# Kernel tuning notes

Measured on AMD Instinct MI355X. Metric: run time of the kernel, lower is better.

The kernel has to match this reference:

```python
"""Hybrid diffusion / flow-matching backbone layer over latent tokens (parallel head groups).

Inputs:
  x      (BATCH, SEQ, D_MODEL)     noisy latent tokens, flattened grid: row = t // GRID_W, col = t % GRID_W
  c      (BATCH, D_MODEL)          per-sample conditioning vector (timestep + pooled condition)
  ctx    (BATCH, CTX_LEN, D_MODEL) context token sequence (un-noised prefix of the same trunk, no grid)
  c_ctx  (D_MODEL,)                learned constant conditioning vector for context tokens
  + per-layer parameters stacked along a leading DEPTH axis.
Output:
  (BATCH, SEQ, D_MODEL) latent stream after DEPTH layers and a final RMSNorm.

Per layer:
  adaLN (shift, scale, gate) x 2 from SiLU(c) (latents) or SiLU(c_ctx) (context) via one linear map;
  RMSNorm -> modulate -> one combined input projection whose columns are split between
    mixer A: 2-D neighbourhood attention (16 heads x 128), learned per-head 2-D relative position bias,
             latent queries attend in one softmax to their clamped min(8,ROWS) x 16 grid window plus all
             context keys; context queries attend to context keys only;
    mixer B: chunked spatial gating unit (gMLP): u * (W_s v + b) over chunks of 128 positions, 4 channel
             groups each with its own bidirectional 128x128 W_s; context and latents are separate sequences;
  per-group RMSNorm, concatenation, one output projection, gated residual;
  RMSNorm -> modulate -> squared-ReLU MLP (4 * D_MODEL), gated residual.
"""
import jax, jax.numpy as jnp
from jax import lax

D_MODEL = 4096
BATCH = 4
SEQ = 4096
DEPTH = 1

GRID_W = 64
CTX_LEN = 256
NA_HEADS = 16
HEAD_DIM = 128
D_NA = NA_HEADS * HEAD_DIM
NA_KH_MAX = 8
NA_KW = 16
D_SGU = D_MODEL - D_NA
SGU_GROUPS = 4
SGU_GROUP_DIM = D_SGU // SGU_GROUPS
SGU_CHUNK = 128
D_IN = 3 * D_NA + 2 * D_SGU
D_FF = 4 * D_MODEL
N_MOD = 6
NORM_EPS = 1e-6


def rmsnorm(x, w):
    xf = x.astype(jnp.float32)
    y = xf * lax.rsqrt(jnp.mean(xf * xf, axis=-1, keepdims=True) + NORM_EPS)
    return (y * w.astype(jnp.float32)).astype(x.dtype)


def adaln(cvec, w_ada, b_ada):
    m = (jax.nn.silu(cvec) @ w_ada + b_ada)[..., None, :]
    return jnp.split(m, N_MOD, axis=-1)


def modulate(h, shift, scale):
    return h * (1 + scale) + shift


def split_proj(proj):
    return jnp.split(proj, [D_NA, 2 * D_NA, 3 * D_NA, 3 * D_NA + D_SGU], axis=-1)


def to_heads(t):
    b, l, _ = t.shape
    return t.reshape(b, l, NA_HEADS, HEAD_DIM)


def neighbourhood_attention(q, k, v, k_ctx, v_ctx, rpb):
    """q, k, v: (B, S, H, dh) latent; k_ctx, v_ctx: (B, C, H, dh); rpb: (H, 2*KH_MAX-1, 2*KW-1)."""
    b, s, h, dh = q.shape
    rows = s // GRID_W
    kh = min(NA_KH_MAX, rows)
    scale = dh ** -0.5
    qg = (q * scale).reshape(b, rows, GRID_W, h, dh)
    kg = k.reshape(b, rows, GRID_W, h, dh)
    vg = v.reshape(b, rows, GRID_W, h, dh)
    cols = jnp.arange(GRID_W)
    col_start = jnp.clip(cols - NA_KW // 2, 0, GRID_W - NA_KW)
    key_cols = col_start[:, None] + jnp.arange(NA_KW)[None, :]
    col_off = key_cols - cols[:, None] + (NA_KW - 1)
    n_win = kh * NA_KW

    def row_block(r):
        r0 = jnp.clip(r - kh // 2, 0, rows - kh)
        q_r = lax.dynamic_index_in_dim(qg, r, axis=1, keepdims=False)
        k_rows = lax.dynamic_slice_in_dim(kg, r0, kh, axis=1)
        v_rows = lax.dynamic_slice_in_dim(vg, r0, kh, axis=1)
        k_win = k_rows[:, :, key_cols]
        v_win = v_rows[:, :, key_cols]
        s_win = jnp.einsum('bqhd,biqjhd->bhqij', q_r, k_win)
        row_off = r0 + jnp.arange(kh) - r + (NA_KH_MAX - 1)
        bias = rpb[:, row_off][:, :, col_off]
        s_win = s_win + jnp.transpose(bias, (0, 2, 1, 3))[None]
        s_ctx = jnp.einsum('bqhd,bchd->bhqc', q_r, k_ctx)
        scores = jnp.concatenate([s_win.reshape(b, h, GRID_W, n_win), s_ctx], axis=-1)
        p = jax.nn.softmax(scores.astype(jnp.float32), axis=-1).astype(v.dtype)
        p_win = p[..., :n_win].reshape(b, h, GRID_W, kh, NA_KW)
        p_ctx = p[..., n_win:]
        return (jnp.einsum('bhqij,biqjhd->bqhd', p_win, v_win)
                + jnp.einsum('bhqc,bchd->bqhd', p_ctx, v_ctx))

    out = lax.map(row_block, jnp.arange(rows))
    return jnp.transpose(out, (1, 0, 2, 3, 4)).reshape(b, s, h * dh)


def context_attention(q, k, v):
    """Context queries attend to all context keys (no position). q, k, v: (B, C, H, dh)."""
    b, l, h, dh = q.shape
    s = jnp.einsum('bqhd,bkhd->bhqk', q * dh ** -0.5, k)
    p = jax.nn.softmax(s.astype(jnp.float32), axis=-1).astype(v.dtype)
    return jnp.einsum('bhqk,bkhd->bqhd', p, v).reshape(b, l, h * dh)


def spatial_gating(u, g, w_s, b_s, norm_w):
    """gMLP spatial gating over chunks of SGU_CHUNK positions. u, g: (B, L, D_SGU) (post-GELU)."""
    b, l, _ = u.shape
    gn = rmsnorm(g, norm_w).reshape(b, l // SGU_CHUNK, SGU_CHUNK, SGU_GROUPS, SGU_GROUP_DIM)
    mixed = jnp.einsum('gpq,bnqgc->bnpgc', w_s, gn) + jnp.transpose(b_s)[None, None, :, :, None]
    return u * mixed.reshape(b, l, D_SGU)


def merge_groups(o_na, o_sgu, gn_na, gn_sgu, w_out):
    return jnp.concatenate([rmsnorm(o_na, gn_na), rmsnorm(o_sgu, gn_sgu)], axis=-1) @ w_out


def squared_relu_mlp(h, w1, w2):
    return jnp.square(jax.nn.relu(h @ w1)) @ w2


def setup_inputs(seed: int = 0) -> dict:
    key = jax.random.key(seed)
    ks = jax.random.split(key, 20)
    f32 = jnp.float32
    nrm = lambda k, shape, s: jax.random.normal(k, shape, f32) * s
    gain = lambda k, shape: 1.0 + 0.01 * jax.random.normal(k, shape, f32)
    return {
        "x": nrm(ks[0], (BATCH, SEQ, D_MODEL), 1.0),
        "c": nrm(ks[1], (BATCH, D_MODEL), 1.0),
        "ctx": nrm(ks[2], (BATCH, CTX_LEN, D_MODEL), 1.0),
        "c_ctx": nrm(ks[3], (D_MODEL,), 1.0),
        "w_ada": nrm(ks[4], (DEPTH, D_MODEL, N_MOD * D_MODEL), D_MODEL ** -0.5),
        "b_ada": nrm(ks[5], (DEPTH, N_MOD * D_MODEL), 0.01),
        "norm1_w": gain(ks[6], (DEPTH, D_MODEL)),
        "w_in": nrm(ks[7], (DEPTH, D_MODEL, D_IN), D_MODEL ** -0.5),
        "rpb": nrm(ks[8], (DEPTH, NA_HEADS, 2 * NA_KH_MAX - 1, 2 * NA_KW - 1), 0.1),
        "sgu_norm_w": gain(ks[9], (DEPTH, D_SGU)),
        "sgu_w": nrm(ks[10], (DEPTH, SGU_GROUPS, SGU_CHUNK, SGU_CHUNK), SGU_CHUNK ** -0.5),
        "sgu_b": gain(ks[11], (DEPTH, SGU_GROUPS, SGU_CHUNK)),
        "grp_norm_na": gain(ks[12], (DEPTH, D_NA)),
        "grp_norm_sgu": gain(ks[13], (DEPTH, D_SGU)),
        "w_out": nrm(ks[14], (DEPTH, D_MODEL, D_MODEL), D_MODEL ** -0.5),
        "norm2_w": gain(ks[15], (DEPTH, D_MODEL)),
        "w_ff1": nrm(ks[16], (DEPTH, D_MODEL, D_FF), D_MODEL ** -0.5),
        "w_ff2": nrm(ks[17], (DEPTH, D_FF, D_MODEL), D_FF ** -0.5),
        "final_norm_w": gain(ks[18], (D_MODEL,)),
    }


def reference(x, c, ctx, c_ctx, w_ada, b_ada, norm1_w, w_in, rpb, sgu_norm_w, sgu_w, sgu_b,
              grp_norm_na, grp_norm_sgu, w_out, norm2_w, w_ff1, w_ff2, final_norm_w):
    for l in range(DEPTH):
        last = l == DEPTH - 1
        sh1, sc1, g1, sh2, sc2, g2 = adaln(c, w_ada[l], b_ada[l])
        csh1, csc1, cg1, csh2, csc2, cg2 = adaln(c_ctx, w_ada[l], b_ada[l])

        h = modulate(rmsnorm(x, norm1_w[l]), sh1, sc1)
        hc = modulate(rmsnorm(ctx, norm1_w[l]), csh1, csc1)
        q, k, v, u, gt = split_proj(h @ w_in[l])
        if last:
            kc, vc = jnp.split(hc @ w_in[l][:, D_NA:3 * D_NA], 2, axis=-1)
        else:
            qc, kc, vc, uc, gc = split_proj(hc @ w_in[l])
        kc_h, vc_h = to_heads(kc), to_heads(vc)
        o_na = neighbourhood_attention(to_heads(q), to_heads(k), to_heads(v), kc_h, vc_h, rpb[l])
        o_sgu = spatial_gating(jax.nn.gelu(u), jax.nn.gelu(gt), sgu_w[l], sgu_b[l], sgu_norm_w[l])
        x = x + g1 * merge_groups(o_na, o_sgu, grp_norm_na[l], grp_norm_sgu[l], w_out[l])

        h2 = modulate(rmsnorm(x, norm2_w[l]), sh2, sc2)
        x = x + g2 * squared_relu_mlp(h2, w_ff1[l], w_ff2[l])

        if not last:
            oc_na = context_attention(to_heads(qc), kc_h, vc_h)
            oc_sgu = spatial_gating(jax.nn.gelu(uc), jax.nn.gelu(gc), sgu_w[l], sgu_b[l], sgu_norm_w[l])
            ctx = ctx + cg1 * merge_groups(oc_na, oc_sgu, grp_norm_na[l], grp_norm_sgu[l], w_out[l])
            hc2 = modulate(rmsnorm(ctx, norm2_w[l]), csh2, csc2)
            ctx = ctx + cg2 * squared_relu_mlp(hc2, w_ff1[l], w_ff2[l])

    return rmsnorm(x, final_norm_w)
```

## Files before the change

### kernel.hip

```cpp
#include <hip/hip_runtime.h>
#include <cstdio>
#include <cstdint>
namespace pg8 {
#define PG8_LAS __attribute__((address_space(3)))
typedef unsigned short bf16_t;
typedef short bf16x8 __attribute__((ext_vector_type(8)));
typedef float f32x4 __attribute__((ext_vector_type(4)));
typedef unsigned u32x4 __attribute__((ext_vector_type(4)));
constexpr int BM = 256, BK = 64, HALF = 128, HTB = HALF * BK * 2  , STAGE_BYTES = 8 * HTB, NXCD = 8, WGM = 8;

__host__ __device__ __forceinline__ int lds_byte(int r, int c) { const int st = (r >> 4) * 2 + (c >> 5), rr = r & 15, cc = c & 31, ob = rr * 64 + cc * 2; return st * 1024 + (ob ^ (((ob >> 9) & 1) << 5)); }
__host__ __device__ __forceinline__ void stage_rc(int b, int& R, int& C) { const int st = b / 1024, sb = b % 1024, swz = sb ^ (((sb >> 9) & 1) << 5); R = (st >> 1) * 16 + swz / 64; C = (st & 1) * 32 + (swz % 64) / 2; }
__host__ __device__ __forceinline__ int perm32(int rho) { const int n = rho >> 4, i = rho & 15; return 8 * (i >> 2) + 4 * n + (i & 3); }

struct Unit { int pm, pn; };
struct Gemm { const bf16_t* A; const bf16_t* Bt; int M, N, K; };

__device__ __forceinline__ void std_map(int wgid, int nM, int nN, Unit& u) {
    const int nwg = nM * nN;
    { const int q = nwg / NXCD, r = nwg % NXCD, xcd = wgid % NXCD, off = wgid / NXCD; wgid = (xcd < r ? xcd * (q + 1) : r * (q + 1) + (xcd - r) * q) + off; }
    const int nig = WGM * nN, gid = wgid / nig, fm = gid * WGM, gsz = (nM - fm) < WGM ? (nM - fm) : WGM;
    u.pm = fm + ((wgid % nig) % gsz); u.pn = (wgid % nig) / gsz;
}
struct StdOrder {
// ... 161 lines not shown
            PG8_WAIT_L(8); PG8_BAR; PG8_WAIT_L(0); PG8_MMA(0, 0, At, B0); PG8_BAR; PG8_SCHED;
            PG8_LDB(B1, 0, 1); PG8_STAGE(PG8_SB(0, 0), b2, voffB);
            PG8_BAR; PG8_WAIT_L(0); PG8_MMA(0, 1, At, B1); PG8_BAR;
            PG8_LDA(At, 0, 1); PG8_STAGE(PG8_SA(0, 0), a2, voffA);
            PG8_BAR; PG8_WAIT_L(0); PG8_MMA(1, 0, At, B0); PG8_BAR; PG8_SCHED;
            PG8_STAGE(PG8_SB(0, 1), b2 + hstep, voffB);
            PG8_WAIT_V(6); PG8_BAR; PG8_MMA(1, 1, At, B1); PG8_BAR;
            PG8_LDB(B0, 1, 0); PG8_SCHED; PG8_LDA(At, 1, 0); PG8_STAGE(PG8_SA(0, 1), a2 + hstep, voffA);
            PG8_WAIT_L(8); PG8_BAR; PG8_WAIT_L(0); PG8_MMA(0, 0, At, B0); PG8_BAR; PG8_SCHED;
            PG8_LDB(B1, 1, 1); PG8_STAGE(PG8_SB(1, 0), b3, voffB);
            PG8_BAR; PG8_WAIT_L(0); PG8_MMA(0, 1, At, B1); PG8_BAR;
            PG8_LDA(At, 1, 1); PG8_STAGE(PG8_SA(1, 0), a3, voffA);
            PG8_BAR; PG8_WAIT_L(0); PG8_MMA(1, 0, At, B0); PG8_BAR; PG8_SCHED;
            PG8_STAGE(PG8_SB(1, 1), b3 + hstep, voffB);
            PG8_WAIT_V(6); PG8_BAR; PG8_MMA(1, 1, At, B1); PG8_BAR;
            }
        }
        if constexpr (ALIGN_EPI) { if (wr == 0) PG8_BAR; }
        if constexpr (!Epi::AFTER_DRAIN) { E(acc, cur, wr, wc, fr, fq); S.done(cur); }
        if (!has_next) break;
#pragma unroll
        for (int a = 0; a < 2; ++a)
#pragma unroll
            for (int b = 0; b < 2; ++b)
#pragma unroll
                for (int m = 0; m < 4; ++m)
#pragma unroll
                    for (int n = 0; n < 2; ++n) acc[a][b][m][n] = (f32x4){0.f, 0.f, 0.f, 0.f};
        cur = nxt; cA = nA; cB = nB; ++ui;
        if constexpr (ALIGN_EPI) { if (wr == 1) PG8_BAR; }
    }
    PG8_WAIT_V(0);
    if constexpr (!ALIGN_EPI) { if (wr == 0) PG8_BAR; }
    PG8_BAR;
    if constexpr (Epi::AFTER_DRAIN) { E.fused(acc, cur, wr, wc, fr, fq, lds, wid, lane); S.done(cur); }
#undef PG8_SA
#undef PG8_SB
#undef PG8_STAGE
#undef PG8_LDA
#undef PG8_LDB
#undef PG8_MMA
#undef PG8_WAIT_V
#undef PG8_WAIT_L
#undef PG8_BAR
#undef PG8_SCHED
}
}

constexpr int NWAVES = 8;
#ifndef MK_N_LAUNCHES
#define MK_N_LAUNCHES 1
#endif
constexpr int N_PHASES = 10;
constexpr int D = 4096, BATCH = 4, SEQ = 4096, GW = 64, CTX = 256;
constexpr int NH = 16, HD = 128, DNA = 2048, DSGU = 2048, DIN = 10240, DFF = 16384, NMODC = 6 * D;
constexpr int M = BATCH * SEQ, MC = BATCH * CTX, MA = M + MC;
constexpr float EPS = 1e-6f;
constexpr float LOG2E = 1.4426950408889634f;
constexpr int ADA_KS = 16, ADA_STRIPS = NMODC / 256;

constexpr size_t MiB = 1u << 20;
constexpr size_t WS_CTL = 0, CTL_ZERO_BYTES = 1 * MiB;
constexpr size_t WS_MODF = 1 * MiB;
constexpr size_t WS_PART = 2 * MiB;
constexpr size_t WS_SSNA = 10 * MiB;
constexpr size_t WS_SSSG = 11 * MiB;
constexpr size_t WS_WIN = 16 * MiB;
constexpr size_t WS_WOUT = 96 * MiB;
constexpr size_t WS_WFF1 = 128 * MiB;
constexpr size_t WS_WFF2 = 256 * MiB;
constexpr size_t WS_A1 = 384 * MiB;
constexpr size_t WS_SLOT = 68 * MiB;
constexpr size_t WS_Q = 520 * MiB;
constexpr size_t WS_K = WS_Q + 1 * WS_SLOT;
constexpr size_t WS_VT = WS_Q + 2 * WS_SLOT;
constexpr size_t WS_U = WS_Q + 3 * WS_SLOT;
constexpr size_t WS_GT = WS_Q + 4 * WS_SLOT;
constexpr size_t WS_A2 = WS_Q + 5 * WS_SLOT;
constexpr size_t WS_H = 520 * MiB;
constexpr size_t WS_END = 1032 * MiB;
static_assert(WS_A1 + (size_t)MA * D * 2 <= WS_Q && WS_K + (size_t)MA * DNA * 2 <= WS_VT && WS_VT + (size_t)DNA * MA * 2 <= WS_U && WS_GT + (size_t)DSGU * M * 2 <= WS_A2 && WS_A2 + (size_t)M * D * 2 <= WS_END && WS_H + (size_t)M * DFF * 2 <= WS_END, "d_ws map");
constexpr int CW_BAR = 4096;

constexpr int RING_OFF = 0, RING_BYTES = 131072;
constexpr int LDSCTL_OFF = RING_BYTES, MISC_OFF = LDSCTL_OFF + 320;
constexpr int LDS_BYTES = 147456;

#define GAS __attribute__((address_space(1)))
#define LAS __attribute__((address_space(3)))
typedef unsigned short bf16;
typedef unsigned v4u __attribute__((ext_vector_type(4)));
typedef unsigned v2u __attribute__((ext_vector_type(2)));
typedef float f32x4 __attribute__((ext_vector_type(4)));
typedef short bf16x8 __attribute__((ext_vector_type(8)));
typedef GAS unsigned gu32;
#define RLX_AGENT __ATOMIC_RELAXED, __HIP_MEMORY_SCOPE_AGENT
#define LDS_WAIT() asm volatile("s_waitcnt lgkmcnt(0)" ::: "memory")
#define VM_WAIT() asm volatile("s_waitcnt vmcnt(0)" ::: "memory")
__device__ __forceinline__ unsigned pk2(float lo, float hi) { return pg8::cvt_pk_bf16(lo, hi); }
__device__ __forceinline__ float bf_lo(unsigned w) { return __builtin_bit_cast(float, w << 16); }
__device__ __forceinline__ float bf_hi(unsigned w) { return __builtin_bit_cast(float, w & 0xffff0000u); }

#define XB_TMO      128
#define XB_XCNT(j)  (256  + 64 * (j))
#define XB_XSUB(j)  (1280 + 64 * (j))
#define XB_XGEN(j)  (2304 + 64 * (j))
#define XB_TOP      3328
#define XB_TOPGEN   3392
#define XCD_BAR_WORDS 3456
#define XB_SPIN_CAP (1u << 18)

__device__ __forceinline__ unsigned xb_ld(unsigned* p)              { return __hip_atomic_load(p, __ATOMIC_RELAXED, __HIP_MEMORY_SCOPE_AGENT); }
__device__ __forceinline__ unsigned xb_add(unsigned* p, unsigned v) { return __hip_atomic_fetch_add(p, v, __ATOMIC_RELAXED, __HIP_MEMORY_SCOPE_AGENT); }
__device__ __forceinline__ unsigned xb_xcc_id() { return (unsigned)__builtin_amdgcn_s_getreg((3 << 11) | 20) & 0xFu; }
#define XB_SPIN(cond, bar) do { unsigned _sp = 0; while (cond) { __builtin_amdgcn_s_sleep(1); \
    if ((++_sp & 255u) == 0u) { if (xb_ld(&(bar)[XB_TMO])) break; if (_sp > XB_SPIN_CAP) { atomicAdd(&(bar)[XB_TMO], 1u); break; } } } } while (0)

struct XcdBarrier {
    unsigned* bar; unsigned x;
    volatile LAS unsigned* st;
};

__device__ __forceinline__ XcdBarrier xcd_barrier_post(unsigned* bar, volatile LAS unsigned* st) {
    XcdBarrier b; b.bar = bar; b.x = xb_xcc_id(); b.st = st;
    if (threadIdx.x == 0) (void)xb_add(&bar[XB_XCNT(b.x)], 1u);
    return b;
}
__device__ __forceinline__ void xcd_barrier_complete(unsigned* bar, unsigned x, unsigned& nloc, unsigned& nx) {
    const unsigned G = gridDim.x * gridDim.y * gridDim.z;
    unsigned sum, cnt, mine, sp = 0u;
    for (;;) {
        sum = 0u; cnt = 0u; mine = 0u;
#pragma unroll
        for (unsigned j = 0; j < 16; ++j) { const unsigned c = xb_ld(&bar[XB_XCNT(j)]); sum += c; cnt += (c > 0u) ? 1u : 0u; mine = (j == x) ? c : mine; }
        if (sum == G) break;
        __builtin_amdgcn_s_sleep(1);
        if ((++sp & 255u) == 0u) { if (xb_ld(&bar[XB_TMO])) break; if (sp > XB_SPIN_CAP) { atomicAdd(&bar[XB_TMO], 1u); break; } }
    }
// ... 106 lines not shown
        const f32x4 o = v[j] * rstd * w4 * (s4 + 1.0f) + h4;
        v2u pk; pk.x = pk2(o.x, o.y); pk.y = pk2(o.z, o.w);
        *(v2u*)(orow + col) = pk; }
}
__device__ __forceinline__ void p1_rows(Frame& F) {
    LAS float* modL = (LAS float*)(F.lds + RING_OFF);
    const int bx = (int)blockIdx.x, b = bx >> 6;
    for (int i = F.tid; i < 2 * D; i += NWAVES * 64) { float s0 = F.b_ada[i], s1 = s0;
#pragma unroll 4
        for (int sp = 0; sp < ADA_KS; ++sp) { s0 += F.part[(size_t)(sp * 5 + b) * NMODC + i]; s1 += F.part[(size_t)(sp * 5 + 4) * NMODC + i]; }
        modL[i] = s0; modL[2 * D + i] = s1; }
    if (F.tid < 480) { const int idx = bx * 480 + F.tid, r = idx / NMODC, j = idx % NMODC; float s = F.b_ada[j];
#pragma unroll 4
        for (int sp = 0; sp < ADA_KS; ++sp) s += F.part[(size_t)(sp * 5 + r) * NMODC + j];
        F.modf[idx] = s; }
    __syncthreads();
    for (int rr = F.wave; rr < 64; rr += NWAVES) { const int row = 64 * bx + rr;
        row_norm_mod<const LAS float*>(F.x + (size_t)row * D, F.norm1_w, modL, modL + D, F.A1 + (size_t)row * D, F.lane); }
    if (F.wave < 4) { const int row = 4 * bx + F.wave;
        row_norm_mod<const LAS float*>(F.ctx + (size_t)row * D, F.norm1_w, modL + 2 * D, modL + 3 * D, F.A1 + (size_t)(M + row) * D, F.lane); }
}
__device__ __forceinline__ void p4_grpnorm(Frame& F) {
    const int gw = (int)blockIdx.x * NWAVES + F.wave, NGW = F.G * NWAVES;
    for (int m = gw; m < M; m += NGW) {
        float sa = 0.f, sg = 0.f;
#pragma unroll
        for (int i = 0; i < 4; ++i) { const f32x4 t = *(const f32x4*)(F.ssna + (size_t)m * 16 + 4 * i); sa += (t.x + t.y) + (t.z + t.w); }
        { const f32x4 t = *(const f32x4*)(F.sssg + (size_t)m * 4); sg = (t.x + t.y) + (t.z + t.w); }
        const float rna = rsqrtf(sa * (1.0f / DNA) + EPS), rsg = rsqrtf(sg * (1.0f / DSGU) + EPS);
        v4u* p = (v4u*)(F.A2 + (size_t)m * D) + F.lane;
#pragma unroll
        for (int j = 0; j < 8; ++j) { v4u w = p[64 * j]; const float r = (j < 4) ? rna : rsg;
            w.x = pk2(bf_lo(w.x) * r, bf_hi(w.x) * r); w.y = pk2(bf_lo(w.y) * r, bf_hi(w.y) * r); w.z = pk2(bf_lo(w.z) * r, bf_hi(w.z) * r); w.w = pk2(bf_lo(w.w) * r, bf_hi(w.w) * r);
            p[64 * j] = w; }
    }
}
__device__ __forceinline__ void p6_rows(Frame& F) {
    const int gw = (int)blockIdx.x * NWAVES + F.wave, NGW = F.G * NWAVES;
    for (int m = gw; m < M; m += NGW) { const float* mf = F.modf + (size_t)(m >> 12) * NMODC;
        row_norm_mod<const float*>(F.out + (size_t)m * D, F.norm2_w, mf + 3 * D, mf + 4 * D, F.A1 + (size_t)m * D, F.lane); }
}
__device__ __forceinline__ void p9_final(Frame& F) {
    const int gw = (int)blockIdx.x * NWAVES + F.wave, NGW = F.G * NWAVES;
    for (int m = gw; m < M; m += NGW) {
        f32x4* xr = (f32x4*)(F.out + (size_t)m * D) + F.lane;
        f32x4 v[16]; float ss = 0.f;
#pragma unroll
        for (int j = 0; j < 16; ++j) { v[j] = xr[64 * j]; ss += (v[j].x * v[j].x + v[j].y * v[j].y) + (v[j].z * v[j].z + v[j].w * v[j].w); }
        const float rstd = rsqrtf(wave_sum(ss) * (1.0f / D) + EPS);
#pragma unroll
        for (int j = 0; j < 16; ++j) xr[64 * j] = v[j] * rstd * ld4(F.fnw + 4 * F.lane + 256 * j);
    }
}
__device__ __forceinline__ void sgu_unit(Frame& F, int b, int n, int grp) {
    const int lane = F.lane, w = F.wave, l15 = lane & 15, g = lane >> 4;
    const int tok0 = b * SEQ + n * 128, cbase = grp * 512;
    LAS float* part = (LAS float*)(F.lds + RING_OFF);
    LAS float* rgs = part + 16 * 128;
    {
        const int hp = lane >> 5, t4 = 4 * (lane & 31);
        float a0 = 0.f, a1 = 0.f, a2 = 0.f, a3 = 0.f;
        const bf16* gp = F.GT + (size_t)(256 * w + hp) * M + tok0 + t4;
#pragma unroll 16
        for (int cc = 0; cc < 128; ++cc) { const v2u v = *(const v2u*)(gp + (size_t)(2 * cc) * M);
            const float f0 = bf_lo(v.x), f1 = bf_hi(v.x), f2 = bf_lo(v.y), f3 = bf_hi(v.y); a0 += f0 * f0; a1 += f1 * f1; a2 += f2 * f2; a3 += f3 * f3; }
        *(LAS f32x4*)(part + (w * 2 + hp) * 128 + t4) = (f32x4){a0, a1, a2, a3};
    }
    __syncthreads();
    if (F.tid < 128) { float s = 0.f;
#pragma unroll
        for (int i = 0; i < 16; ++i) s += part[i * 128 + F.tid];
        rgs[F.tid] = rsqrtf(s * (1.0f / DSGU) + EPS); }
    __syncthreads();
    const int p = 16 * w + l15, token = tok0 + p;
    bf16x8 wf[4];
#pragma unroll
    for (int ks = 0; ks < 4; ++ks) { const int q0 = ks * 32 + 8 * g; const float* wp = F.sgu_w + (size_t)(grp * 128 + p) * 128 + q0;
        const f32x4 w0 = *(const f32x4*)wp, w1 = *(const f32x4*)(wp + 4); const f32x4 r0 = *(const LAS f32x4*)(rgs + q0), r1 = *(const LAS f32x4*)(rgs + q0 + 4);
        v4u pk; pk.x = pk2(w0.x * r0.x, w0.y * r0.y); pk.y = pk2(w0.z * r0.z, w0.w * r0.w); pk.z = pk2(w1.x * r1.x, w1.y * r1.y); pk.w = pk2(w1.z * r1.z, w1.w * r1.w);
        wf[ks] = __builtin_bit_cast(bf16x8, pk); }
    const float bias = F.sgu_b[grp * 128 + p];
    float ssq = 0.f;
#pragma unroll 2
    for (int ct = 0; ct < 32; ++ct) {
        f32x4 d = (f32x4){0.f, 0.f, 0.f, 0.f};
        const bf16* gp = F.GT + (size_t)(cbase + 16 * ct + l15) * M + tok0 + 8 * g;
#pragma unroll
        for (int ks = 0; ks < 4; ++ks) { const bf16x8 gf = *(const bf16x8*)(gp + ks * 32); d = __builtin_amdgcn_mfma_f32_16x16x32_bf16(gf, wf[ks], d, 0, 0, 0); }
        const int ch = cbase + 16 * ct + 4 * g;
        const f32x4 nw = *(const f32x4*)(F.sgu_norm_w + ch);
        const v2u uu = *(const v2u*)(F.UB + (size_t)token * DSGU + ch);
        const float o0 = bf_lo(uu.x) * (nw.x * d[0] + bias), o1 = bf_hi(uu.x) * (nw.y * d[1] + bias), o2 = bf_lo(uu.y) * (nw.z * d[2] + bias), o3 = bf_hi(uu.y) * (nw.w * d[3] + bias);
        ssq += (o0 * o0 + o1 * o1) + (o2 * o2 + o3 * o3);
        v2u pk; pk.x = pk2(o0, o1); pk.y = pk2(o2, o3);
        *(v2u*)(F.A2 + (size_t)token * D + DNA + ch) = pk;
    }
    ssq += __shfl_xor(ssq, 16); ssq += __shfl_xor(ssq, 32);
    if (g == 0) F.sssg[(size_t)token * 4 + grp] = ssq;
    __syncthreads();
}
__device__ __forceinline__ void attn_unit(Frame& F, int b, int h, int r, int j) {
    const int lane = F.lane, q = lane & 15, g = lane >> 4;
    const int qcol = 16 * j + q, qtok = b * SEQ + r * GW + qcol;
    int r0 = r - 4; r0 = r0 < 0 ? 0 : (r0 > 56 ? 56 : r0);
    int cs = qcol - 8; cs = cs < 0 ? 0 : (cs > 48 ? 48 : cs);
    const int band0 = (j == 0) ? 0 : (j == 1 ? 8 : (j == 2 ? 24 : 32));
    bf16x8 qf[4];
#pragma unroll
    for (int ds = 0; ds < 4; ++ds) qf[ds] = *(const bf16x8*)(F.QB + (size_t)qtok * DNA + h * HD + ds * 32 + 8 * g);
    f32x4 o[8];
#pragma unroll
    for (int dt = 0; dt < 8; ++dt) o[dt] = (f32x4){0.f, 0.f, 0.f, 0.f};
    float mrun = -1e30f, lrun = 0.f;
    const bf16* kbase = F.KB + (size_t)q * DNA + h * HD + 8 * g;
    const bf16* vbase = F.VT + (size_t)(h * HD + q) * MA + 4 * g;
    for (int step = 0; step < 16; ++step) {
        const bool win = step < 8;
        const int T0 = win ? (b * SEQ + (r0 + step) * GW + band0) : (M + b * CTX + (step - 8) * 32);
        f32x4 s[2];
#pragma unroll
        for (int tt = 0; tt < 2; ++tt) { s[tt] = (f32x4){0.f, 0.f, 0.f, 0.f};
#pragma unroll
            for (int ds = 0; ds < 4; ++ds) { const bf16x8 kf = *(const bf16x8*)(kbase + (size_t)(T0 + 16 * tt) * DNA + ds * 32); s[tt] = __builtin_amdgcn_mfma_f32_16x16x32_bf16(kf, qf[ds], s[tt], 0, 0, 0); } }
        if (win) { const float* bp = F.rpb + (size_t)(h * 15 + (r0 + step - r + 7)) * 31;
#pragma unroll
            for (int tt = 0; tt < 2; ++tt)
#pragma unroll
                for (int rg = 0; rg < 4; ++rg) { const int kc = band0 + 16 * tt + 4 * g + rg; const bool valid = (kc >= cs) && (kc < cs + 16);
                    int co = kc - qcol + 15; co = co < 0 ? 0 : (co > 30 ? 30 : co);
                    const float bias = bp[co] * LOG2E; s[tt][rg] = valid ? s[tt][rg] + bias : -1e30f; } }
        float mx = fmaxf(fmaxf(fmaxf(s[0][0], s[0][1]), fmaxf(s[0][2], s[0][3])), fmaxf(fmaxf(s[1][0], s[1][1]), fmaxf(s[1][2], s[1][3])));
        mx = fmaxf(mx, __shfl_xor(mx, 16)); mx = fmaxf(mx, __shfl_xor(mx, 32));
        const float mn = fmaxf(mrun, mx), alpha = __builtin_amdgcn_exp2f(mrun - mn); mrun = mn;
        float ps = 0.f;
#pragma unroll
        for (int tt = 0; tt < 2; ++tt)
#pragma unroll
            for (int rg = 0; rg < 4; ++rg) { s[tt][rg] = __builtin_amdgcn_exp2f(s[tt][rg] - mn); ps += s[tt][rg]; }
        lrun = lrun * alpha + ps;
#pragma unroll
        for (int dt = 0; dt < 8; ++dt) o[dt] *= alpha;
        v4u pk; pk.x = pk2(s[0][0], s[0][1]); pk.y = pk2(s[0][2], s[0][3]); pk.z = pk2(s[1][0], s[1][1]); pk.w = pk2(s[1][2], s[1][3]);
        const bf16x8 pf = __builtin_bit_cast(bf16x8, pk);
#pragma unroll
        for (int dt = 0; dt < 8; ++dt) { const bf16* vp = vbase + (size_t)(dt * 16) * MA + T0;
            v4u vv; const v2u lo = *(const v2u*)vp, hi = *(const v2u*)(vp + 16); vv.x = lo.x; vv.y = lo.y; vv.z = hi.x; vv.w = hi.y;
            o[dt] = __builtin_amdgcn_mfma_f32_16x16x32_bf16(__builtin_bit_cast(bf16x8, vv), pf, o[dt], 0, 0, 0); }
    }
    lrun += __shfl_xor(lrun, 16); lrun += __shfl_xor(lrun, 32);
    const float inv = 1.0f / lrun; float ssq = 0.f;
    bf16* op = F.A2 + (size_t)qtok * D + h * HD + 4 * g;
#pragma unroll
    for (int dt = 0; dt < 8; ++dt) { const f32x4 v = o[dt] * inv; ssq += (v.x * v.x + v.y * v.y) + (v.z * v.z + v.w * v.w);
        v2u pk; pk.x = pk2(v.x, v.y); pk.y = pk2(v.z, v.w); *(v2u*)(op + dt * 16) = pk; }
    ssq += __shfl_xor(ssq, 16); ssq += __shfl_xor(ssq, 32);
    if (g == 0) F.ssna[(size_t)qtok * 16 + h] = ssq;
}
__device__ __forceinline__ void p3_mixers(Frame& F) {
    for (int uid = (int)blockIdx.x; uid < BATCH * 32 * 4; uid += F.G) sgu_unit(F, uid >> 7, (uid >> 2) & 31, uid & 3);
    const int gw = (int)blockIdx.x * NWAVES + F.wave, NGW = F.G * NWAVES;
    for (int uid = gw; uid < BATCH * NH * GW * 4; uid += NGW) attn_unit(F, uid >> 12, (uid >> 8) & 15, (uid >> 2) & 63, uid & 3);
}

struct Args { const float* in[19]; float* out; unsigned char* ws; int ph_lo, ph_hi; };
__global__ void __launch_bounds__(NWAVES * 64, 2) mk_fwd(Args args) {
    extern __shared__ __attribute__((aligned(16))) unsigned char lds[];
    Frame F;
    F.lds = (LAS unsigned char*)lds;
    F.MISC = (volatile LAS unsigned*)(F.lds + MISC_OFF);
    F.tid = threadIdx.x; F.lane = F.tid & 63; F.wave = __builtin_amdgcn_readfirstlane(F.tid >> 6);
    F.G = gridDim.x;
    unsigned char* ws = args.ws;
    F.ctl = (gu32*)(ws + WS_CTL);
    F.x = args.in[0]; F.c = args.in[1]; F.ctx = args.in[2]; F.cctx = args.in[3]; F.w_ada = args.in[4]; F.b_ada = args.in[5]; F.norm1_w = args.in[6]; F.w_in = args.in[7]; F.rpb = args.in[8];
    F.sgu_norm_w = args.in[9]; F.sgu_w = args.in[10]; F.sgu_b = args.in[11]; F.gna = args.in[12]; F.gsgu = args.in[13]; F.w_out = args.in[14]; F.norm2_w = args.in[15];
    F.w_ff1 = args.in[16]; F.w_ff2 = args.in[17]; F.fnw = args.in[18]; F.out = args.out;
    F.modf = (float*)(ws + WS_MODF); F.part = (float*)(ws + WS_PART); F.ssna = (float*)(ws + WS_SSNA); F.sssg = (float*)(ws + WS_SSSG);
    F.Wt_in = (bf16*)(ws + WS_WIN); F.Wt_out = (bf16*)(ws + WS_WOUT); F.Wt_ff1 = (bf16*)(ws + WS_WFF1); F.Wt_ff2 = (bf16*)(ws + WS_WFF2);
    F.A1 = (bf16*)(ws + WS_A1); F.QB = (bf16*)(ws + WS_Q); F.KB = (bf16*)(ws + WS_K); F.VT = (bf16*)(ws + WS_VT); F.UB = (bf16*)(ws + WS_U); F.GT = (bf16*)(ws + WS_GT);
    F.A2 = (bf16*)(ws + WS_A2); F.HB = (bf16*)(ws + WS_H);
    for (int u = F.tid; u < (LDS_BYTES - LDSCTL_OFF) / 4; u += NWAVES * 64) ((LAS unsigned*)(F.lds + LDSCTL_OFF))[u] = 0u;
    __syncthreads();
    XcdBarrier bar; bar.bar = (unsigned*)(F.ctl + CW_BAR); bar.x = 0; bar.st = nullptr;
    if (MK_N_LAUNCHES == 1) bar = xcd_barrier_post((unsigned*)(F.ctl + CW_BAR), F.MISC + 8);
    const int lo = args.ph_lo, hi = args.ph_hi;
#define IN(k) (lo <= (k) && (k) < hi)
#define SEAM(k) do { if (IN(k) && IN((k) + 1)) xcd_barrier(bar); } while (0)

    if (IN(0)) { p0_prologue(F); } SEAM(0);
    if (IN(1)) { p1_rows(F); } SEAM(1);
    if (IN(2)) {
        pg8::Gemm g{F.A1, F.Wt_in, MA, DIN, D}; pg8::InProjOrder S; S.G = F.G; S.c = (int)blockIdx.x;
        pg8::EpiInProj E{F.QB, WS_SLOT / 2, 0.08838834764831845f * LOG2E};
        pg8::gemm_phase<pg8::EpiInProj, pg8::InProjOrder, true, true>(F.lds + RING_OFF, g, S, E);
    } SEAM(2);
    if (IN(3)) { p3_mixers(F); } SEAM(3);
    if (IN(4)) { p4_grpnorm(F); } SEAM(4);
    if (IN(5)) {
        pg8::Gemm g{F.A2, F.Wt_out, M, D, D}; pg8::StdOrder S; S.init(M, D, F.G, (int)blockIdx.x);
        pg8::EpiGatedRes E{F.x, F.out, D, F.modf + 2 * D, NMODC};
        pg8::gemm_phase<pg8::EpiGatedRes, pg8::StdOrder, true, true>(F.lds + RING_OFF, g, S, E);
    } SEAM(5);
    if (IN(6)) { p6_rows(F); } SEAM(6);
    if (IN(7)) {
        pg8::Gemm g{F.A1, F.Wt_ff1, M, DFF, D}; pg8::StdOrder S; S.init(M, DFF, F.G, (int)blockIdx.x);
        pg8::EpiRelu2 E{F.HB, DFF};
        pg8::gemm_phase<pg8::EpiRelu2, pg8::StdOrder, true, true>(F.lds + RING_OFF, g, S, E);
    } SEAM(7);
    if (IN(8)) {
        pg8::Gemm g{F.HB, F.Wt_ff2, M, D, DFF}; pg8::StdOrder S; S.init(M, D, F.G, (int)blockIdx.x);
        pg8::EpiGatedRes E{F.out, F.out, D, F.modf + 5 * D, NMODC};
        pg8::gemm_phase<pg8::EpiGatedRes, pg8::StdOrder, true, true>(F.lds + RING_OFF, g, S, E);
    } SEAM(8);
    if (IN(9)) { p9_final(F); }
#undef IN
#undef SEAM
}

extern "C" void kernel_launch(void* const* d_in, const int* in_sizes, int n_in, void* d_out, int out_size, void* d_ws, size_t ws_size, hipStream_t stream) {
    static int grid = 0;
    if (grid == 0) {
        if (n_in != 19 || in_sizes[0] != M * D || out_size != M * D || ws_size < WS_END) { fprintf(stderr, "kernel_launch: unexpected shapes / workspace (%zu)\n", ws_size); grid = -1; return; }
        int dev = 0, cus = 0, per_cu = 0;
        if (hipGetDevice(&dev) != hipSuccess || hipDeviceGetAttribute(&cus, hipDeviceAttributeMultiprocessorCount, dev) != hipSuccess) { grid = -1; return; }
        if (hipFuncSetAttribute((const void*)mk_fwd, hipFuncAttributeMaxDynamicSharedMemorySize, LDS_BYTES) != hipSuccess) { grid = -1; return; }
        if (hipOccupancyMaxActiveBlocksPerMultiprocessor(&per_cu, (const void*)mk_fwd, NWAVES * 64, LDS_BYTES) != hipSuccess || per_cu < 1) { fprintf(stderr, "kernel_launch: occupancy query says %d\n", per_cu); }
        (void)hipGetLastError();
        if (cus < 256) { fprintf(stderr, "kernel_launch: needs 256 CUs, device has %d\n", cus); grid = -1; return; }
        grid = 256;
    }
    if (grid < 0) return;
    if (hipMemsetAsync((char*)d_ws + WS_CTL, 0, CTL_ZERO_BYTES, stream) != hipSuccess) return;
    Args a{};
    for (int i = 0; i < 19; ++i) a.in[i] = (const float*)d_in[i];
    a.out = (float*)d_out; a.ws = (unsigned char*)d_ws;
    if (MK_N_LAUNCHES == 1) { a.ph_lo = 0; a.ph_hi = N_PHASES; hipLaunchKernelGGL(mk_fwd, dim3(grid), dim3(NWAVES * 64), LDS_BYTES, stream, a); }
    else for (int p = 0; p < N_PHASES; ++p) { a.ph_lo = p; a.ph_hi = p + 1; hipLaunchKernelGGL(mk_fwd, dim3(grid), dim3(NWAVES * 64), LDS_BYTES, stream, a); }
}
```

Measured before the change: 6.505 ms.

## Restructure neighbourhood attention: row-pair sharing, LDS-staged context K/V, software-pipelined SGU

Each wave now processes two adjacent query rows per unit, so the shared window K/V fragments are loaded once and reused for both rows. The context keys/values and the log2e-scaled relative position bias are staged into LDS once per block (one batch-head per block, mapped by XCD), instead of being read from global memory by every wave. The online softmax skips the rescale unless the running max rises by more than a threshold, and the row reductions use permlane swaps. The SGU loop is software-pipelined four tiles deep, and REP_PHASE macros are added for per-phase timing. The cost is more register pressure, a fixed block-to-(batch,head) mapping that assumes a specific grid size, and an LDS control-word offset that was moved to make room.

Result: faster. 6.030 ms (-7.3%).

```diff
diff --git a/kernel.hip b/kernel.hip
--- a/kernel.hip
+++ b/kernel.hip
@@ -237,6 +237,10 @@
 #define MK_N_LAUNCHES 1
 #endif
 constexpr int N_PHASES = 10;
+#ifndef REP_PHASE
+#define REP_PHASE -1
+#endif
+#define REPS(k) (((k) == REP_PHASE) ? 2 : 1)
 constexpr int D = 4096, BATCH = 4, SEQ = 4096, GW = 64, CTX = 256;
 constexpr int NH = 16, HD = 128, DNA = 2048, DSGU = 2048, DIN = 10240, DFF = 16384, NMODC = 6 * D;
 constexpr int M = BATCH * SEQ, MC = BATCH * CTX, MA = M + MC;
@@ -268,7 +272,7 @@
 constexpr int CW_BAR = 4096;
 
 constexpr int RING_OFF = 0, RING_BYTES = 131072;
-constexpr int LDSCTL_OFF = RING_BYTES, MISC_OFF = LDSCTL_OFF + 320;
+constexpr int LDSCTL_OFF = 143360, MISC_OFF = LDSCTL_OFF + 320;
 constexpr int LDS_BYTES = 147456;
 
 #define GAS __attribute__((address_space(1)))
@@ -481,6 +485,21 @@
         for (int j = 0; j < 16; ++j) xr[64 * j] = v[j] * rstd * ld4(F.fnw + 4 * F.lane + 256 * j);
     }
 }
+struct SguTile { bf16x8 gf[4]; f32x4 nw; v2u uu; };
+__device__ __forceinline__ void sgu_load(SguTile& t, const bf16* gp, const float* nwp, const bf16* up, int ct) {
+#pragma unroll
+    for (int ks = 0; ks < 4; ++ks) t.gf[ks] = *(const bf16x8*)(gp + (size_t)(16 * ct) * M + ks * 32);
+    t.nw = *(const f32x4*)(nwp + 16 * ct); t.uu = *(const v2u*)(up + 16 * ct);
+}
+__device__ __forceinline__ void sgu_compute(const SguTile& t, const bf16x8 (&wf)[4], float bias, float& ssq, bf16* op, int ct) {
+    f32x4 d = (f32x4){0.f, 0.f, 0.f, 0.f};
+#pragma unroll
+    for (int ks = 0; ks < 4; ++ks) d = __builtin_amdgcn_mfma_f32_16x16x32_bf16(t.gf[ks], wf[ks], d, 0, 0, 0);
+    const float o0 = bf_lo(t.uu.x) * (t.nw.x * d[0] + bias), o1 = bf_hi(t.uu.x) * (t.nw.y * d[1] + bias), o2 = bf_lo(t.uu.y) * (t.nw.z * d[2] + bias), o3 = bf_hi(t.uu.y) * (t.nw.w * d[3] + bias);
+    ssq += (o0 * o0 + o1 * o1) + (o2 * o2 + o3 * o3);
+    v2u pk; pk.x = pk2(o0, o1); pk.y = pk2(o2, o3);
+    *(v2u*)(op + 16 * ct) = pk;
+}
 __device__ __forceinline__ void sgu_unit(Frame& F, int b, int n, int grp) {
     const int lane = F.lane, w = F.wave, l15 = lane & 15, g = lane >> 4;
     const int tok0 = b * SEQ + n * 128, cbase = grp * 512;
@@ -490,7 +509,7 @@
         const int hp = lane >> 5, t4 = 4 * (lane & 31);
         float a0 = 0.f, a1 = 0.f, a2 = 0.f, a3 = 0.f;
         const bf16* gp = F.GT + (size_t)(256 * w + hp) * M + tok0 + t4;
-#pragma unroll 16
+#pragma unroll 32
         for (int cc = 0; cc < 128; ++cc) { const v2u v = *(const v2u*)(gp + (size_t)(2 * cc) * M);
             const float f0 = bf_lo(v.x), f1 = bf_hi(v.x), f2 = bf_lo(v.y), f3 = bf_hi(v.y); a0 += f0 * f0; a1 += f1 * f1; a2 += f2 * f2; a3 += f3 * f3; }
         *(LAS f32x4*)(part + (w * 2 + hp) * 128 + t4) = (f32x4){a0, a1, a2, a3};
@@ -510,85 +529,179 @@
         wf[ks] = __builtin_bit_cast(bf16x8, pk); }
     const float bias = F.sgu_b[grp * 128 + p];
     float ssq = 0.f;
-#pragma unroll 2
-    for (int ct = 0; ct < 32; ++ct) {
-        f32x4 d = (f32x4){0.f, 0.f, 0.f, 0.f};
-        const bf16* gp = F.GT + (size_t)(cbase + 16 * ct + l15) * M + tok0 + 8 * g;
-#pragma unroll
-        for (int ks = 0; ks < 4; ++ks) { const bf16x8 gf = *(const bf16x8*)(gp + ks * 32); d = __builtin_amdgcn_mfma_f32_16x16x32_bf16(gf, wf[ks], d, 0, 0, 0); }
-        const int ch = cbase + 16 * ct + 4 * g;
-        const f32x4 nw = *(const f32x4*)(F.sgu_norm_w + ch);
-        const v2u uu = *(const v2u*)(F.UB + (size_t)token * DSGU + ch);
-        const float o0 = bf_lo(uu.x) * (nw.x * d[0] + bias), o1 = bf_hi(uu.x) * (nw.y * d[1] + bias), o2 = bf_lo(uu.y) * (nw.z * d[2] + bias), o3 = bf_hi(uu.y) * (nw.w * d[3] + bias);
-        ssq += (o0 * o0 + o1 * o1) + (o2 * o2 + o3 * o3);
-        v2u pk; pk.x = pk2(o0, o1); pk.y = pk2(o2, o3);
-        *(v2u*)(F.A2 + (size_t)token * D + DNA + ch) = pk;
+    const bf16* gp = F.GT + (size_t)(cbase + l15) * M + tok0 + 8 * g;
+    const float* nwp = F.sgu_norm_w + cbase + 4 * g;
+    const bf16* up = F.UB + (size_t)token * DSGU + cbase + 4 * g;
+    bf16* op = F.A2 + (size_t)token * D + DNA + cbase + 4 * g;
+    SguTile ta, tb, tc, td;
+    sgu_load(ta, gp, nwp, up, 0); sgu_load(tb, gp, nwp, up, 1); sgu_load(tc, gp, nwp, up, 2);
+    for (int ct = 0; ct < 32; ct += 4) {
+        sgu_load(td, gp, nwp, up, ct + 3);
+        sgu_compute(ta, wf, bias, ssq, op, ct);
+        if (ct + 4 < 32) sgu_load(ta, gp, nwp, up, ct + 4);
+        sgu_compute(tb, wf, bias, ssq, op, ct + 1);
+        if (ct + 5 < 32) sgu_load(tb, gp, nwp, up, ct + 5);
+        sgu_compute(tc, wf, bias, ssq, op, ct + 2);
+        if (ct + 6 < 32) sgu_load(tc, gp, nwp, up, ct + 6);
+        sgu_compute(td, wf, bias, ssq, op, ct + 3);
     }
     ssq += __shfl_xor(ssq, 16); ssq += __shfl_xor(ssq, 32);
     if (g == 0) F.sssg[(size_t)token * 4 + grp] = ssq;
     __syncthreads();
 }
-__device__ __forceinline__ void attn_unit(Frame& F, int b, int h, int r, int j) {
+constexpr int CK_STRIDE = 272, CV_STRIDE = 528;
+constexpr int CK_OFF = 0, CV_OFF = 256 * CK_STRIDE, RPB_OFF = CV_OFF + 128 * CV_STRIDE + 64, ATT_LDS_END = RPB_OFF + 15 * 31 * 4 + 256;
+static_assert(ATT_LDS_END <= LDSCTL_OFF, "attention LDS image below the control words");
+__device__ __forceinline__ float xrow16_max(float x) {
+    auto s = __builtin_amdgcn_permlane16_swap(__float_as_uint(x), __float_as_uint(x), false, false);
+    x = fmaxf(__uint_as_float(s[0]), __uint_as_float(s[1]));
+    auto t = __builtin_amdgcn_permlane32_swap(__float_as_uint(x), __float_as_uint(x), false, false);
+    return fmaxf(__uint_as_float(t[0]), __uint_as_float(t[1]));
+}
+__device__ __forceinline__ float xrow16_sum(float x) {
+    auto s = __builtin_amdgcn_permlane16_swap(__float_as_uint(x), __float_as_uint(x), false, false);
+    x = __uint_as_float(s[0]) + __uint_as_float(s[1]);
+    auto t = __builtin_amdgcn_permlane32_swap(__float_as_uint(x), __float_as_uint(x), false, false);
+    return __uint_as_float(t[0]) + __uint_as_float(t[1]);
+}
+__device__ __forceinline__ void win_load_k(bf16x8 (&k)[2][4], const bf16* kb, int T0) {
+#pragma unroll
+    for (int tt = 0; tt < 2; ++tt)
+#pragma unroll
+        for (int ds = 0; ds < 4; ++ds) k[tt][ds] = *(const bf16x8*)(kb + (size_t)(T0 + 4 * tt) * DNA + ds * 32);
+}
+__device__ __forceinline__ void win_load_v(bf16x8 (&v)[8], const bf16* vb, int T0) {
+#pragma unroll
+    for (int dt = 0; dt < 8; ++dt) v[dt] = *(const bf16x8*)(vb + (size_t)(dt * 16) * MA + T0);
+}
+__device__ __forceinline__ void attn_scores(const bf16x8 (&k)[2][4], const bf16x8 (&qf)[4], f32x4 (&s)[2]) {
+#pragma unroll
+    for (int tt = 0; tt < 2; ++tt) { s[tt] = (f32x4){0.f, 0.f, 0.f, 0.f};
+#pragma unroll
+        for (int ds = 0; ds < 4; ++ds) s[tt] = __builtin_amdgcn_mfma_f32_16x16x32_bf16(k[tt][ds], qf[ds], s[tt], 0, 0, 0); }
+}
+template <bool WIN> __device__ __forceinline__ bf16x8 attn_softmax(f32x4 (&s)[2], const LAS float* bp, int lo, f32x4 (&o)[8], float& mrun, float& lrun) {
+    if (WIN) {
+        float bv[8];
+#pragma unroll
+        for (int i = 0; i < 8; ++i) bv[i] = bp[i];
+        asm volatile("" : "+v"(bv[0]), "+v"(bv[1]), "+v"(bv[2]), "+v"(bv[3]), "+v"(bv[4]), "+v"(bv[5]), "+v"(bv[6]), "+v"(bv[7]));
+#pragma unroll
+        for (int i = 0; i < 8; ++i) { const bool valid = (unsigned)(i - lo) < 16u; s[i >> 2][i & 3] = valid ? s[i >> 2][i & 3] + bv[i] : -1e30f; }
+    }
+    float mx = fmaxf(fmaxf(fmaxf(s[0][0], s[0][1]), fmaxf(s[0][2], s[0][3])), fmaxf(fmaxf(s[1][0], s[1][1]), fmaxf(s[1][2], s[1][3])));
+    mx = xrow16_max(mx);
+    if (__builtin_amdgcn_ballot_w64(mx > mrun + 8.0f)) {
+        const float mn = fmaxf(mrun, mx), alpha = __builtin_amdgcn_exp2f(mrun - mn); mrun = mn; lrun *= alpha;
+#pragma unroll
+        for (int dt = 0; dt < 8; ++dt) o[dt] *= alpha;
+    }
+    float ps = 0.f;
+#pragma unroll
+    for (int tt = 0; tt < 2; ++tt)
+#pragma unroll
+        for (int rg = 0; rg < 4; ++rg) { s[tt][rg] = __builtin_amdgcn_exp2f(s[tt][rg] - mrun); ps += s[tt][rg]; }
+    lrun += ps;
+    v4u pk; pk.x = pk2(s[0][0], s[0][1]); pk.y = pk2(s[0][2], s[0][3]); pk.z = pk2(s[1][0], s[1][1]); pk.w = pk2(s[1][2], s[1][3]);
+    return __builtin_bit_cast(bf16x8, pk);
+}
+__device__ __forceinline__ void attn_pv(const bf16x8 (&v)[8], bf16x8 pf, f32x4 (&o)[8]) {
+#pragma unroll
+    for (int dt = 0; dt < 8; ++dt) o[dt] = __builtin_amdgcn_mfma_f32_16x16x32_bf16(v[dt], pf, o[dt], 0, 0, 0);
+}
+__device__ __forceinline__ void attn_pair(Frame& F, int b, int h, int P, int j) {
     const int lane = F.lane, q = lane & 15, g = lane >> 4;
-    const int qcol = 16 * j + q, qtok = b * SEQ + r * GW + qcol;
-    int r0 = r - 4; r0 = r0 < 0 ? 0 : (r0 > 56 ? 56 : r0);
+    const int rA = 2 * P, rB = rA + 1;
+    const int qcol = 16 * j + q, qtokA = b * SEQ + rA * GW + qcol, qtokB = qtokA + GW;
+    int r0A = rA - 4; r0A = r0A < 0 ? 0 : (r0A > 56 ? 56 : r0A);
+    int r0B = rB - 4; r0B = r0B < 0 ? 0 : (r0B > 56 ? 56 : r0B);
+    const int dB = r0B - r0A;
     int cs = qcol - 8; cs = cs < 0 ? 0 : (cs > 48 ? 48 : cs);
     const int band0 = (j == 0) ? 0 : (j == 1 ? 8 : (j == 2 ? 24 : 32));
-    bf16x8 qf[4];
-#pragma unroll
-    for (int ds = 0; ds < 4; ++ds) qf[ds] = *(const bf16x8*)(F.QB + (size_t)qtok * DNA + h * HD + ds * 32 + 8 * g);
-    f32x4 o[8];
-#pragma unroll
-    for (int dt = 0; dt < 8; ++dt) o[dt] = (f32x4){0.f, 0.f, 0.f, 0.f};
-    float mrun = -1e30f, lrun = 0.f;
-    const bf16* kbase = F.KB + (size_t)q * DNA + h * HD + 8 * g;
-    const bf16* vbase = F.VT + (size_t)(h * HD + q) * MA + 4 * g;
-    for (int step = 0; step < 16; ++step) {
-        const bool win = step < 8;
-        const int T0 = win ? (b * SEQ + (r0 + step) * GW + band0) : (M + b * CTX + (step - 8) * 32);
-        f32x4 s[2];
-#pragma unroll
-        for (int tt = 0; tt < 2; ++tt) { s[tt] = (f32x4){0.f, 0.f, 0.f, 0.f};
-#pragma unroll
-            for (int ds = 0; ds < 4; ++ds) { const bf16x8 kf = *(const bf16x8*)(kbase + (size_t)(T0 + 16 * tt) * DNA + ds * 32); s[tt] = __builtin_amdgcn_mfma_f32_16x16x32_bf16(kf, qf[ds], s[tt], 0, 0, 0); } }
-        if (win) { const float* bp = F.rpb + (size_t)(h * 15 + (r0 + step - r + 7)) * 31;
+    bf16x8 qfA[4], qfB[4];
+#pragma unroll
+    for (int ds = 0; ds < 4; ++ds) { qfA[ds] = *(const bf16x8*)(F.QB + (size_t)qtokA * DNA + h * HD + ds * 32 + 8 * g); qfB[ds] = *(const bf16x8*)(F.QB + (size_t)qtokB * DNA + h * HD + ds * 32 + 8 * g); }
+    f32x4 oA[8], oB[8];
+#pragma unroll
+    for (int dt = 0; dt < 8; ++dt) { oA[dt] = (f32x4){0.f, 0.f, 0.f, 0.f}; oB[dt] = (f32x4){0.f, 0.f, 0.f, 0.f}; }
+    float mA = -1e30f, lA = 0.f, mB = -1e30f, lB = 0.f;
+    const bf16* kb = F.KB + (size_t)(8 * (q >> 2) + (q & 3)) * DNA + h * HD + 8 * g;
+    const bf16* vb = F.VT + (size_t)(h * HD + q) * MA + 8 * g;
+    const int lo = cs - (band0 + 8 * g);
+    const LAS float* rpA = (const LAS float*)(F.lds + RPB_OFF) + (r0A - rA + 7) * 31 + (band0 + 8 * g - qcol + 15);
+    const int Tw = b * SEQ + r0A * GW + band0;
+    const int last = 7 + dB;
+    bf16x8 Kf[2][4], Vf[8];
+    win_load_k(Kf, kb, Tw); win_load_v(Vf, vb, Tw);
+#pragma unroll
+    for (int st = 0; st < 9; ++st) {
+        if (st == 8 && dB == 0) break;
+        const bool doA = st < 8, doB = (st >= 1 || dB == 0) && (st < 8 || dB == 1);
+        f32x4 sA[2], sB[2];
+        if (doA) attn_scores(Kf, qfA, sA);
+        if (doB) attn_scores(Kf, qfB, sB);
+        __builtin_amdgcn_sched_barrier(0);
+        if (st + 1 <= last) win_load_k(Kf, kb, Tw + (st + 1) * GW);
+        bf16x8 pfA, pfB;
+        if (doA) pfA = attn_softmax<true>(sA, rpA + st * 31, lo, oA, mA, lA);
+        if (doB) pfB = attn_softmax<true>(sB, rpA + (st - 1) * 31, lo, oB, mB, lB);
+        if (doA && doB) asm volatile("" : "+v"(pfA), "+v"(pfB));
+        if (doA) attn_pv(Vf, pfA, oA);
+        if (doB) attn_pv(Vf, pfB, oB);
+        __builtin_amdgcn_sched_barrier(0);
+        if (st + 1 <= last) win_load_v(Vf, vb, Tw + (st + 1) * GW);
+    }
+    {
+        const LAS unsigned char* ck = F.lds + CK_OFF + q * CK_STRIDE + 16 * g;
+        const LAS unsigned char* cv = F.lds + CV_OFF + q * CV_STRIDE + 16 * g;
+#pragma unroll 2
+        for (int sbk = 0; sbk < 8; ++sbk) {
+            bf16x8 kc[2][4], vc[8];
 #pragma unroll
             for (int tt = 0; tt < 2; ++tt)
 #pragma unroll
-                for (int rg = 0; rg < 4; ++rg) { const int kc = band0 + 16 * tt + 4 * g + rg; const bool valid = (kc >= cs) && (kc < cs + 16);
-                    int co = kc - qcol + 15; co = co < 0 ? 0 : (co > 30 ? 30 : co);
-                    const float bias = bp[co] * LOG2E; s[tt][rg] = valid ? s[tt][rg] + bias : -1e30f; } }
-        float mx = fmaxf(fmaxf(fmaxf(s[0][0], s[0][1]), fmaxf(s[0][2], s[0][3])), fmaxf(fmaxf(s[1][0], s[1][1]), fmaxf(s[1][2], s[1][3])));
-        mx = fmaxf(mx, __shfl_xor(mx, 16)); mx = fmaxf(mx, __shfl_xor(mx, 32));
-        const float mn = fmaxf(mrun, mx), alpha = __builtin_amdgcn_exp2f(mrun - mn); mrun = mn;
-        float ps = 0.f;
-#pragma unroll
-        for (int tt = 0; tt < 2; ++tt)
-#pragma unroll
-            for (int rg = 0; rg < 4; ++rg) { s[tt][rg] = __builtin_amdgcn_exp2f(s[tt][rg] - mn); ps += s[tt][rg]; }
-        lrun = lrun * alpha + ps;
-#pragma unroll
-        for (int dt = 0; dt < 8; ++dt) o[dt] *= alpha;
-        v4u pk; pk.x = pk2(s[0][0], s[0][1]); pk.y = pk2(s[0][2], s[0][3]); pk.z = pk2(s[1][0], s[1][1]); pk.w = pk2(s[1][2], s[1][3]);
-        const bf16x8 pf = __builtin_bit_cast(bf16x8, pk);
-#pragma unroll
-        for (int dt = 0; dt < 8; ++dt) { const bf16* vp = vbase + (size_t)(dt * 16) * MA + T0;
-            v4u vv; const v2u lo = *(const v2u*)vp, hi = *(const v2u*)(vp + 16); vv.x = lo.x; vv.y = lo.y; vv.z = hi.x; vv.w = hi.y;
-            o[dt] = __builtin_amdgcn_mfma_f32_16x16x32_bf16(__builtin_bit_cast(bf16x8, vv), pf, o[dt], 0, 0, 0); }
-    }
-    lrun += __shfl_xor(lrun, 16); lrun += __shfl_xor(lrun, 32);
-    const float inv = 1.0f / lrun; float ssq = 0.f;
-    bf16* op = F.A2 + (size_t)qtok * D + h * HD + 4 * g;
-#pragma unroll
-    for (int dt = 0; dt < 8; ++dt) { const f32x4 v = o[dt] * inv; ssq += (v.x * v.x + v.y * v.y) + (v.z * v.z + v.w * v.w);
-        v2u pk; pk.x = pk2(v.x, v.y); pk.y = pk2(v.z, v.w); *(v2u*)(op + dt * 16) = pk; }
-    ssq += __shfl_xor(ssq, 16); ssq += __shfl_xor(ssq, 32);
-    if (g == 0) F.ssna[(size_t)qtok * 16 + h] = ssq;
+                for (int ds = 0; ds < 4; ++ds) kc[tt][ds] = *(const LAS bf16x8*)(ck + (sbk * 32 + tt * 16) * CK_STRIDE + ds * 64);
+#pragma unroll
+            for (int dt = 0; dt < 8; ++dt) vc[dt] = *(const LAS bf16x8*)(cv + (dt * 16) * CV_STRIDE + sbk * 64);
+            f32x4 sA[2], sB[2];
+            attn_scores(kc, qfA, sA); attn_scores(kc, qfB, sB);
+            bf16x8 pfA = attn_softmax<false>(sA, nullptr, 0, oA, mA, lA);
+            bf16x8 pfB = attn_softmax<false>(sB, nullptr, 0, oB, mB, lB);
+            asm volatile("" : "+v"(pfA), "+v"(pfB));
+            attn_pv(vc, pfA, oA); attn_pv(vc, pfB, oB);
+        }
+    }
+#pragma unroll
+    for (int rr = 0; rr < 2; ++rr) {
+        f32x4 (&o)[8] = rr ? oB : oA; const int qtok = rr ? qtokB : qtokA;
+        const float lsum = xrow16_sum(rr ? lB : lA);
+        const float inv = 1.0f / lsum; float ssq = 0.f;
+        bf16* op = F.A2 + (size_t)qtok * D + h * HD + 4 * g;
+#pragma unroll
+        for (int dt = 0; dt < 8; ++dt) { const f32x4 v = o[dt] * inv; ssq += (v.x * v.x + v.y * v.y) + (v.z * v.z + v.w * v.w);
+            v2u pk; pk.x = pk2(v.x, v.y); pk.y = pk2(v.z, v.w); *(v2u*)(op + dt * 16) = pk; }
+        ssq = xrow16_sum(ssq);
+        if (g == 0) F.ssna[(size_t)qtok * 16 + h] = ssq;
+    }
 }
 __device__ __forceinline__ void p3_mixers(Frame& F) {
+    __syncthreads();
+    for (int rep = 0; rep < REPS(31); ++rep)
     for (int uid = (int)blockIdx.x; uid < BATCH * 32 * 4; uid += F.G) sgu_unit(F, uid >> 7, (uid >> 2) & 31, uid & 3);
-    const int gw = (int)blockIdx.x * NWAVES + F.wave, NGW = F.G * NWAVES;
-    for (int uid = gw; uid < BATCH * NH * GW * 4; uid += NGW) attn_unit(F, uid >> 12, (uid >> 8) & 15, (uid >> 2) & 63, uid & 3);
+    const int xcd = (int)blockIdx.x & 7, li = (int)blockIdx.x >> 3, bh = xcd * 8 + (li >> 2), b = bh >> 4, h = bh & 15, wi = li & 3;
+    {
+        for (int ch = F.tid; ch < 4096; ch += NWAVES * 64) { const int row = ch >> 4, c16 = ch & 15, k = row & 31;
+            const int pos = (row & ~31) + ((k >> 2) & 1) * 16 + 4 * (k >> 3) + (k & 3);
+            const v4u v = *(const v4u*)(F.KB + (size_t)(M + b * CTX + row) * DNA + h * HD + c16 * 8);
+            *(LAS v4u*)(F.lds + CK_OFF + pos * CK_STRIDE + c16 * 16) = v; }
+        for (int ch = F.tid; ch < 4096; ch += NWAVES * 64) { const int row = ch >> 5, c16 = ch & 31;
+            const v4u v = *(const v4u*)(F.VT + (size_t)(h * HD + row) * MA + M + b * CTX + c16 * 8);
+            *(LAS v4u*)(F.lds + CV_OFF + row * CV_STRIDE + c16 * 16) = v; }
+        for (int i = F.tid; i < 15 * 31; i += NWAVES * 64) ((LAS float*)(F.lds + RPB_OFF))[i] = F.rpb[h * 15 * 31 + i] * LOG2E;
+    }
+    __syncthreads();
+    for (int rep = 0; rep < REPS(32); ++rep)
+    for (int t = 0; t < 4; ++t) attn_pair(F, b, h, 8 * t + 2 * wi + (F.wave >> 2), F.wave & 3);
 }
 
 struct Args { const float* in[19]; float* out; unsigned char* ws; int ph_lo, ph_hi; };
@@ -616,14 +729,14 @@
 #define IN(k) (lo <= (k) && (k) < hi)
 #define SEAM(k) do { if (IN(k) && IN((k) + 1)) xcd_barrier(bar); } while (0)
 
-    if (IN(0)) { p0_prologue(F); } SEAM(0);
+    if (IN(0)) { for (int rep = 0; rep < REPS(0); ++rep) p0_prologue(F); } SEAM(0);
     if (IN(1)) { p1_rows(F); } SEAM(1);
     if (IN(2)) {
         pg8::Gemm g{F.A1, F.Wt_in, MA, DIN, D}; pg8::InProjOrder S; S.G = F.G; S.c = (int)blockIdx.x;
         pg8::EpiInProj E{F.QB, WS_SLOT / 2, 0.08838834764831845f * LOG2E};
         pg8::gemm_phase<pg8::EpiInProj, pg8::InProjOrder, true, true>(F.lds + RING_OFF, g, S, E);
     } SEAM(2);
-    if (IN(3)) { p3_mixers(F); } SEAM(3);
+    if (IN(3)) { for (int rep = 0; rep < REPS(3); ++rep) p3_mixers(F); } SEAM(3);
     if (IN(4)) { p4_grpnorm(F); } SEAM(4);
     if (IN(5)) {
         pg8::Gemm g{F.A2, F.Wt_out, M, D, D}; pg8::StdOrder S; S.init(M, D, F.G, (int)blockIdx.x);
@@ -631,7 +744,7 @@
         pg8::gemm_phase<pg8::EpiGatedRes, pg8::StdOrder, true, true>(F.lds + RING_OFF, g, S, E);
     } SEAM(5);
     if (IN(6)) { p6_rows(F); } SEAM(6);
-    if (IN(7)) {
+    if (IN(7)) for (int rep = 0; rep < REPS(7); ++rep) {
         pg8::Gemm g{F.A1, F.Wt_ff1, M, DFF, D}; pg8::StdOrder S; S.init(M, DFF, F.G, (int)blockIdx.x);
         pg8::EpiRelu2 E{F.HB, DFF};
         pg8::gemm_phase<pg8::EpiRelu2, pg8::StdOrder, true, true>(F.lds + RING_OFF, g, S, E);
```
